# Optimization experiments

Hardware: AMD Instinct MI355X
Metric: run time of the kernel (lower is better)

## Reference

```python
"""Two-layer YOCO-style hybrid decoder trunk (causal).

Layer 0 (self-decoder): sandwich-normed, SiLU-gated dilated sliding-window attention
  with three head groups (window, dilation) = (128,1), (512,4), (2048,16) and
  partial rotary (first quarter of head dims, theta 500000). Group outputs are
  merged per head slot with weights proportional to their softmax denominators.
Shared K/V: from the residual stream after layer 0, one MLA latent (low-rank
  compressed c_kv plus one decoupled rotary key) is computed and up-projected to
  per-head keys / values once; every later layer attends to it.
Layer 1 (cross-decoder): sandwich-normed, SiLU-gated multi-head latent attention
  with its own low-rank query path, attending causally to the shared K/V.

Inputs:  x (BATCH, SEQ, D_MODEL) float32, positions (BATCH, SEQ) int32, weights.
Output:  (BATCH, SEQ, D_MODEL) float32.
"""
import jax, jax.numpy as jnp
from jax import lax

D_MODEL = 1024
BATCH = 32
SEQ = 2048
DEPTH = 2

N_A_LAYERS = DEPTH // 2
N_B_LAYERS = DEPTH - N_A_LAYERS

NORM_EPS = 1e-6

A_WINDOWS = (128, 512, 2048)
A_DILATIONS = (1, 4, 16)
A_GROUPS = 3
A_HEADS = 8
A_HEAD_DIM = 128
A_WIDTH = A_HEADS * A_HEAD_DIM
A_ROT_DIM = A_HEAD_DIM // 4
A_ROPE_THETA = 500000.0
BAND_BLOCK = 128
A_IN_WIDTH = A_GROUPS * 3 * A_WIDTH + A_WIDTH

B_HEADS = 16
B_NOPE = 64
B_ROPE = 32
B_QK_DIM = B_NOPE + B_ROPE
B_VDIM = 64
B_WIDTH = B_HEADS * B_VDIM
B_Q_LORA = 384
B_KV_LORA = 256
B_ROPE_THETA = 10000.0
B_IN_WIDTH = B_Q_LORA + B_WIDTH
ATTN_BLOCK = 128


def rms_norm(x, g):
    xf = x.astype(jnp.float32)
    y = xf * lax.rsqrt(jnp.mean(xf * xf, axis=-1, keepdims=True) + NORM_EPS)
    return (y * g.astype(jnp.float32)).astype(x.dtype)


def rope(x, positions, theta):
    dim = x.shape[-1]
    half = dim // 2
    inv_freq = 1.0 / (theta ** (jnp.arange(half, dtype=jnp.float32) * (2.0 / dim)))
    ang = positions.astype(jnp.float32)[..., None] * inv_freq
    cos = jnp.cos(ang)[:, :, None, :]
    sin = jnp.sin(ang)[:, :, None, :]
    xf = x.astype(jnp.float32)
    x1, x2 = xf[..., :half], xf[..., half:]
    out = jnp.concatenate([x1 * cos - x2 * sin, x2 * cos + x1 * sin], axis=-1)
    return out.astype(x.dtype)


def partial_rope(x, positions):
    return jnp.concatenate(
        [rope(x[..., :A_ROT_DIM], positions, A_ROPE_THETA), x[..., A_ROT_DIM:]], axis=-1)


def dilated_window_attention(q, k, v, window, dilation):
    """Causal dilated window: query t sees t - j*dilation for j = 0..window/dilation.
    Keys are gathered by stride via residue classes mod dilation; inside each class
    the pattern is a dilation-1 window handled with banded query/key blocks.
    q, k, v: (B, T, H, Dh). Returns o (B, T, H, Dh) f32 and lse (B, T, H) f32."""
    B, T, H, Dh = q.shape
    L = T // dilation
    w_sub = window // dilation
    Q = BAND_BLOCK
    nb = -(-L // Q)
    Lp = nb * Q

    def split(a):
        a = a.reshape(B, L, dilation, H, Dh).transpose(0, 2, 1, 3, 4)
        a = jnp.pad(a, ((0, 0), (0, 0), (0, Lp - L), (0, 0), (0, 0)))
        return a.reshape(B, dilation, nb, Q, H, Dh)

    def band(a):
        prev = jnp.pad(a, ((0, 0), (0, 0), (1, 0), (0, 0), (0, 0), (0, 0)))[:, :, :-1]
        return jnp.concatenate([prev, a], axis=3)

    qb = split(q)
    kb = band(split(k))
    vb = band(split(v))
    s = jnp.einsum('brnqhd,brnkhd->brnhqk', qb, kb,
                   preferred_element_type=jnp.float32) * (A_HEAD_DIM ** -0.5)
    qi = jnp.arange(Q)[:, None]
    ki = jnp.arange(2 * Q)[None, :]
    dist = Q + qi - ki
    key_pos = (jnp.arange(nb)[:, None, None] - 1) * Q + ki[None]
    allowed = (dist >= 0)[None] & (dist <= w_sub)[None] & (key_pos >= 0)
    s = jnp.where(allowed[None, None, :, None], s, -jnp.inf)
    m = jnp.max(s, axis=-1, keepdims=True)
    p = jnp.exp(s - m)
    l = jnp.sum(p, axis=-1)
    o = jnp.einsum('brnhqk,brnkhd->brnqhd', p, vb.astype(jnp.float32))
    l_q = l.transpose(0, 1, 2, 4, 3)
    o = o / l_q[..., None]
    lse = (m[..., 0] + jnp.log(l)).transpose(0, 1, 2, 4, 3)
    o = o.reshape(B, dilation, Lp, H, Dh)[:, :, :L].transpose(0, 2, 1, 3, 4).reshape(B, T, H, Dh)
    lse = lse.reshape(B, dilation, Lp, H)[:, :, :L].transpose(0, 2, 1, 3).reshape(B, T, H)
    return o, lse


def mixer_a(h, positions, w_in, w_out):
    B, T, _ = h.shape
    proj = h @ w_in
    qkv = proj[..., :A_GROUPS * 3 * A_WIDTH].reshape(B, T, A_GROUPS, 3, A_HEADS, A_HEAD_DIM)
    z = proj[..., A_GROUPS * 3 * A_WIDTH:]
    outs, lses = [], []
    for g in range(A_GROUPS):
        q = partial_rope(qkv[:, :, g, 0], positions)
        k = partial_rope(qkv[:, :, g, 1], positions)
        v = qkv[:, :, g, 2]
        o, lse = dilated_window_attention(q, k, v, A_WINDOWS[g], A_DILATIONS[g])
        outs.append(o)
        lses.append(lse)
    wts = jax.nn.softmax(jnp.stack(lses, axis=0), axis=0)
    o = jnp.einsum('gbth,gbthd->bthd', wts, jnp.stack(outs, axis=0))
    y = o.reshape(B, T, A_WIDTH).astype(h.dtype) * jax.nn.silu(z)
    return y @ w_out


def shared_latent_kv(h, positions, kv_norm, kv_w_down, kv_latent_norm, kv_w_up):
    B, T, _ = h.shape
    hn = rms_norm(h, kv_norm)
    ckr = hn @ kv_w_down
    c_kv = rms_norm(ckr[..., :B_KV_LORA], kv_latent_norm)
    k_rope = rope(ckr[..., B_KV_LORA:][:, :, None, :], positions, B_ROPE_THETA)
    kv = (c_kv @ kv_w_up).reshape(B, T, B_HEADS, B_NOPE + B_VDIM)
    k = jnp.concatenate(
        [kv[..., :B_NOPE], jnp.broadcast_to(k_rope, (B, T, B_HEADS, B_ROPE))], axis=-1)
    v = kv[..., B_NOPE:]
    return k, v


def causal_block_attention(q, k, v):
    B, T, H, Dq = q.shape
    Dv = v.shape[-1]
    nb = T // ATTN_BLOCK
    q_blocks = q.reshape(B, nb, ATTN_BLOCK, H, Dq).transpose(1, 0, 2, 3, 4)
    k_pos = jnp.arange(T)
    vf = v.astype(jnp.float32)

    def one_block(args):
        qb, idx = args
        s = jnp.einsum('bqhd,bkhd->bhqk', qb, k,
                       preferred_element_type=jnp.float32) * (B_QK_DIM ** -0.5)
        q_pos = idx * ATTN_BLOCK + jnp.arange(ATTN_BLOCK)
        mask = k_pos[None, :] <= q_pos[:, None]
        p = jax.nn.softmax(jnp.where(mask[None, None], s, -jnp.inf), axis=-1)
        return jnp.einsum('bhqk,bkhd->bqhd', p, vf)

    o = lax.map(one_block, (q_blocks, jnp.arange(nb)))
    return o.transpose(1, 0, 2, 3, 4).reshape(B, T, H, Dv)


def mixer_b(h, positions, k, v, w_in, q_norm, w_q_up, w_out):
    B, T, _ = h.shape
    proj = h @ w_in
    c_q = rms_norm(proj[..., :B_Q_LORA], q_norm)
    z = proj[..., B_Q_LORA:]
    q = (c_q @ w_q_up).reshape(B, T, B_HEADS, B_QK_DIM)
    q = jnp.concatenate([q[..., :B_NOPE], rope(q[..., B_NOPE:], positions, B_ROPE_THETA)], axis=-1)
    o = causal_block_attention(q, k, v)
    y = o.reshape(B, T, B_WIDTH).astype(h.dtype) * jax.nn.silu(z)
    return y @ w_out


def setup_inputs(seed: int = 0) -> dict:
    key = jax.random.key(seed)
    ks = jax.random.split(key, 20)
    f32 = jnp.float32

    def w(k, shape, fan_in):
        return jax.random.normal(k, shape, f32) * (fan_in ** -0.5)

    def gain(k, shape):
        return 1.0 + 0.01 * jax.random.normal(k, shape, f32)

    x = jax.random.normal(ks[0], (BATCH, SEQ, D_MODEL), f32)
    offsets = jax.random.randint(ks[1], (BATCH, 1), 0, 4096, dtype=jnp.int32)
    positions = offsets + jnp.arange(SEQ, dtype=jnp.int32)[None, :]
    return {
        "x": x,
        "positions": positions,
        "a_pre_norm": gain(ks[2], (N_A_LAYERS, D_MODEL)),
        "a_w_in": w(ks[3], (N_A_LAYERS, D_MODEL, A_IN_WIDTH), D_MODEL),
        "a_w_out": w(ks[4], (N_A_LAYERS, A_WIDTH, D_MODEL), A_WIDTH),
        "a_post_norm": gain(ks[5], (N_A_LAYERS, D_MODEL)),
        "kv_norm": gain(ks[6], (D_MODEL,)),
        "kv_w_down": w(ks[7], (D_MODEL, B_KV_LORA + B_ROPE), D_MODEL),
        "kv_latent_norm": gain(ks[8], (B_KV_LORA,)),
        "kv_w_up": w(ks[9], (B_KV_LORA, B_HEADS * (B_NOPE + B_VDIM)), B_KV_LORA),
        "b_pre_norm": gain(ks[10], (N_B_LAYERS, D_MODEL)),
        "b_w_in": w(ks[11], (N_B_LAYERS, D_MODEL, B_IN_WIDTH), D_MODEL),
        "b_q_norm": gain(ks[12], (N_B_LAYERS, B_Q_LORA)),
        "b_w_q_up": w(ks[13], (N_B_LAYERS, B_Q_LORA, B_HEADS * B_QK_DIM), B_Q_LORA),
        "b_w_out": w(ks[14], (N_B_LAYERS, B_WIDTH, D_MODEL), B_WIDTH),
        "b_post_norm": gain(ks[15], (N_B_LAYERS, D_MODEL)),
    }


def reference(x, positions, a_pre_norm, a_w_in, a_w_out, a_post_norm,
              kv_norm, kv_w_down, kv_latent_norm, kv_w_up,
              b_pre_norm, b_w_in, b_q_norm, b_w_q_up, b_w_out, b_post_norm):
    h = x
    k_shared = None
    v_shared = None
    for layer in range(DEPTH):
        if layer < N_A_LAYERS:
            i = layer
            y = mixer_a(rms_norm(h, a_pre_norm[i]), positions, a_w_in[i], a_w_out[i])
            h = h + rms_norm(y, a_post_norm[i])
        else:
            if layer == N_A_LAYERS:
                k_shared, v_shared = shared_latent_kv(
                    h, positions, kv_norm, kv_w_down, kv_latent_norm, kv_w_up)
            i = layer - N_A_LAYERS
            y = mixer_b(rms_norm(h, b_pre_norm[i]), positions, k_shared, v_shared,
                        b_w_in[i], b_q_norm[i], b_w_q_up[i], b_w_out[i])
            h = h + rms_norm(y, b_post_norm[i])
    return h
```

## Files before the change

kernel.hip:

```cpp
#include <hip/hip_runtime.h>
#include <hip/hip_cooperative_groups.h>
#include <cstdint>
#include <cstdio>
namespace cg = cooperative_groups;

#define DI __device__ __forceinline__
#define LAS __attribute__((address_space(3)))
typedef unsigned short bf16_t;
typedef short bf16x8 __attribute__((ext_vector_type(8)));
typedef float f32x16 __attribute__((ext_vector_type(16)));
typedef float f32x4 __attribute__((ext_vector_type(4)));
typedef float f32x2 __attribute__((ext_vector_type(2)));
typedef unsigned u32x4 __attribute__((ext_vector_type(4)));
typedef unsigned u32x2 __attribute__((ext_vector_type(2)));
typedef __bf16 bfv2 __attribute__((ext_vector_type(2)));

#define MFMA(a, b, c) __builtin_amdgcn_mfma_f32_32x32x16_bf16((a), (b), (c), 0, 0, 0)

constexpr int T_SEQ = 2048;
constexpr int DM = 1024;
constexpr int NBATCH = 32;
constexpr float QSCALE_A = 0.08838834764831845f * 1.4426950408889634f;
constexpr float QSCALE_B = 0.10206207261596575f * 1.4426950408889634f;
constexpr float LOG2E = 1.4426950408889634f;
// ... 77 lines not shown
DI unsigned xb_ld(unsigned* p)              { return __hip_atomic_load(p, __ATOMIC_RELAXED, __HIP_MEMORY_SCOPE_AGENT); }
DI unsigned xb_add(unsigned* p, unsigned v) { return __hip_atomic_fetch_add(p, v, __ATOMIC_RELAXED, __HIP_MEMORY_SCOPE_AGENT); }
DI unsigned xb_xcc_id() { return (unsigned)__builtin_amdgcn_s_getreg((3 << 11) | 20) & 0xFu; }
#define XB_SPIN(cond, bar) do { unsigned _sp = 0; while (cond) { __builtin_amdgcn_s_sleep(1); \
    if ((++_sp & 255u) == 0u) { if (xb_ld(&(bar)[XB_TMO])) break; if (_sp > XB_SPIN_CAP) { atomicAdd(&(bar)[XB_TMO], 1u); break; } } } } while (0)
struct XcdBarrier { unsigned* bar; unsigned x; volatile LAS unsigned* st; };
DI XcdBarrier xcd_barrier_post(unsigned* bar, volatile LAS unsigned* st) {
    XcdBarrier b; b.bar = bar; b.x = xb_xcc_id(); b.st = st;
    if (threadIdx.x == 0) (void)xb_add(&bar[XB_XCNT(b.x)], 1u);
    return b;
}
DI void xcd_barrier_complete(unsigned* bar, unsigned x, unsigned& nloc, unsigned& nx) {
    const unsigned G = gridDim.x * gridDim.y * gridDim.z;
    unsigned sum, cnt, mine, sp = 0u;
    for (;;) {
        sum = 0u; cnt = 0u; mine = 0u;
#pragma unroll
        for (unsigned j = 0; j < 16; ++j) { const unsigned c = xb_ld(&bar[XB_XCNT(j)]); sum += c; cnt += (c > 0u) ? 1u : 0u; mine = (j == x) ? c : mine; }
        if (sum == G) break;
        __builtin_amdgcn_s_sleep(1);
        if ((++sp & 255u) == 0u) { if (xb_ld(&bar[XB_TMO])) break; if (sp > XB_SPIN_CAP) { atomicAdd(&bar[XB_TMO], 1u); break; } }
    }
    nloc = mine > 0u ? mine : 1u; nx = cnt > 0u ? cnt : 1u;
}
DI void xcd_barrier(const XcdBarrier& b) {
    asm volatile("s_waitcnt vmcnt(0)" ::: "memory");
    __syncthreads();
    if (threadIdx.x == 0) {
        unsigned* bar = b.bar;
        __builtin_amdgcn_s_waitcnt(0);
        unsigned nloc = b.st[0], nx = b.st[1];
        if (nloc == 0u) { xcd_barrier_complete(bar, b.x, nloc, nx); b.st[0] = nloc; b.st[1] = nx; }
        const unsigned old = xb_add(&bar[XB_XSUB(b.x)], 1u);
        const unsigned gen = old / nloc;
        if (old + 1u == (gen + 1u) * nloc) {
            __builtin_amdgcn_fence(__ATOMIC_RELEASE, "agent");
            asm volatile("s_waitcnt vmcnt(0)" ::: "memory");
            const unsigned og = xb_add(&bar[XB_TOP], 1u);
            const unsigned tg = og / nx;
            if (og + 1u == (tg + 1u) * nx) xb_add(&bar[XB_TOPGEN], 1u);
            else XB_SPIN(xb_ld(&bar[XB_TOPGEN]) == tg, bar);
            __builtin_amdgcn_fence(__ATOMIC_ACQUIRE, "agent");
            xb_add(&bar[XB_XGEN(b.x)], 1u);
            asm volatile("s_waitcnt vmcnt(0)" ::: "memory");
        } else {
            XB_SPIN(xb_ld(&bar[XB_XGEN(b.x)]) == gen, bar);
            __builtin_amdgcn_fence(__ATOMIC_ACQUIRE, "agent");
            asm volatile("s_waitcnt vmcnt(0)" ::: "memory");
        }
    }
    __syncthreads();
}

DI void transpose_weight(const float* __restrict__ W, bf16_t* __restrict__ WT, int K, int N, int Npad, const float* __restrict__ gain, char* smem) {
    float (*Tl)[33] = (float (*)[33])smem;
    const int t = tid();
    const int ntk = K >> 6, ntn = Npad >> 5, ntiles = ntk * ntn;
    for (int tile = bidx(); tile < ntiles; tile += gridDim.x) {
        const int kt = tile % ntk, nt = tile / ntk;
        const int k0 = kt << 6, n0 = nt << 5;
        __syncthreads();
        if (t < 256) {
#pragma unroll
            for (int i = 0; i < 2; ++i) {
                const int k = (t >> 3) + 32 * i, n = 4 * (t & 7);
                f32x4 v = {0.f, 0.f, 0.f, 0.f};
                if (n0 + n < N) v = *(const f32x4*)(W + (long)(k0 + k) * N + n0 + n);
                const float gk = gain ? gain[k0 + k] : 1.0f;
                Tl[k][n] = v.x * gk; Tl[k][n + 1] = v.y * gk; Tl[k][n + 2] = v.z * gk; Tl[k][n + 3] = v.w * gk;
            }
        }
        __syncthreads();
        if (t < 256) {
            const int n = t >> 3, c = t & 7;
            float f[8];
#pragma unroll
            for (int j = 0; j < 8; ++j) f[j] = Tl[8 * c + j][n];
            *(u32x4*)(WT + (long)(n0 + n) * K + k0 + 8 * c) = pack8(f);
        }
    }
}

DI int lds_byte(int r, int c) { const int st = (r >> 4) * 2 + (c >> 5), rr = r & 15, cc = c & 31, ob = rr * 64 + cc * 2; return st * 1024 + (ob ^ (((ob >> 9) & 1) << 5)); }
DI void stage_rc(int b, int& R, int& C) { const int st = b / 1024, sb = b % 1024, swz = sb ^ (((sb >> 9) & 1) << 5); R = (st >> 1) * 16 + swz / 64; C = (st & 1) * 32 + (swz % 64) / 2; }
#define GLDS(gp, lp) __builtin_amdgcn_global_load_lds((const unsigned*)(gp), (LAS unsigned*)(lp), 16, 0, 0)
#define HTB 16384
DI void gemm_mainloop(const bf16_t* __restrict__ a0, long aoff1, long aoff2, long aoff3,
                      const bf16_t* __restrict__ bp, long b_stride, int K, char* smem, f32x4 (&acc)[2][2][4][2]) {
    const int t = tid(), lane = t & 63, wid = t >> 6, wr = wid >> 2, wc = wid & 3, fr = lane & 15, fq = lane >> 4;
    LAS char* sl = (LAS char*)smem;
    LAS char* lw = sl + t * 16;
    const int intra = (fr * 64 + fq * 16) ^ ((fr >> 3) << 5);
    const LAS char* ra = sl + wr * 8192 + intra;
    const LAS char* rb = sl + 4 * HTB + wc * 4096 + intra;
#define LAUNDER_OFFS asm volatile("" : "+s"(aoff1), "+s"(aoff2), "+s"(aoff3), "+s"(b_stride))
#define STAGE_A(b, h, kt) do { const long _ko = (long)(kt) * 64; GLDS(a0 + (((h) ? aoff2 : 0L) + _ko), lw + ((b) * 2 + (h)) * HTB); GLDS(a0 + (((h) ? aoff3 : aoff1) + _ko), lw + ((b) * 2 + (h)) * HTB + 8192); } while (0)
#define STAGE_B(b, h, kt) do { const long _ko = (long)(kt) * 64 + (long)((h) * 128) * b_stride; GLDS(bp + _ko, lw + (4 + (b) * 2 + (h)) * HTB); GLDS(bp + (_ko + 64 * b_stride), lw + (4 + (b) * 2 + (h)) * HTB + 8192); } while (0)
#define LDA(dst, b, h) _Pragma("unroll") for (int m = 0; m < 4; ++m) _Pragma("unroll") for (int k = 0; k < 2; ++k) dst[m][k] = *(const LAS bf16x8*)(ra + ((b) * 2 + (h)) * HTB + m * 2048 + k * 1024)
#define LDB(dst, b, h) _Pragma("unroll") for (int n = 0; n < 2; ++n) _Pragma("unroll") for (int k = 0; k < 2; ++k) dst[n][k] = *(const LAS bf16x8*)(rb + ((b) * 2 + (h)) * HTB + n * 2048 + k * 1024)
#define MMA(ai, bj, At, Bt) do { __builtin_amdgcn_s_setprio(1); \
    _Pragma("unroll") for (int m = 0; m < 4; ++m) _Pragma("unroll") for (int n = 0; n < 2; ++n) _Pragma("unroll") for (int k = 0; k < 2; ++k) \
        acc[ai][bj][m][n] = __builtin_amdgcn_mfma_f32_16x16x32_bf16(Bt[n][k], At[m][k], acc[ai][bj][m][n], 0, 0, 0); \
    __builtin_amdgcn_s_setprio(0); } while (0)
#define WAIT_V(n) asm volatile("s_waitcnt vmcnt(" #n ")" ::: "memory")
#define WAIT_L(n) asm volatile("s_waitcnt lgkmcnt(" #n ")" ::: "memory")
#define BAR __builtin_amdgcn_s_barrier()
#define SCHED __builtin_amdgcn_sched_barrier(0)
#pragma unroll
    for (int a = 0; a < 2; ++a)
#pragma unroll
        for (int b = 0; b < 2; ++b)
#pragma unroll
            for (int m = 0; m < 4; ++m)
#pragma unroll
                for (int n = 0; n < 2; ++n) acc[a][b][m][n] = (f32x4){0.f, 0.f, 0.f, 0.f};
    bf16x8 At[4][2], B0[2][2], B1[2][2];
    const int nt = K >> 6;
    STAGE_B(0, 0, 0); STAGE_A(0, 0, 0);
    STAGE_B(0, 1, 0); STAGE_A(0, 1, 0);
    if (wr == 1) BAR;
    WAIT_V(4); BAR;
    STAGE_B(1, 0, 1); STAGE_A(1, 0, 1); STAGE_B(1, 1, 1);
    WAIT_V(6); BAR;
    for (int tt = 0; tt < nt - 2; tt += 2) {
        LAUNDER_OFFS;
        LDB(B0, 0, 0); SCHED; LDA(At, 0, 0); STAGE_A(1, 1, tt + 1);
        WAIT_L(8); BAR; WAIT_L(0); MMA(0, 0, At, B0); BAR; SCHED;
        LDB(B1, 0, 1); STAGE_B(0, 0, tt + 2);
        BAR; WAIT_L(0); MMA(0, 1, At, B1); BAR;
        LDA(At, 0, 1); STAGE_A(0, 0, tt + 2);
        BAR; WAIT_L(0); MMA(1, 0, At, B0); BAR; SCHED;
        STAGE_B(0, 1, tt + 2);
        WAIT_V(6); BAR; MMA(1, 1, At, B1); BAR;
// ... 768 lines not shown
            for (int db = 0; db < NDB; ++db)
#pragma unroll
                for (int i = 0; i < 16; ++i) o[db][i] *= alpha;
            const char* vp = st + KB + q * VS + h * 16;
#pragma unroll
            for (int kb = 0; kb < 4; ++kb) {
                if (k0 + kb * 32 <= qw0 + 31) {
                    u32x4 pa, pb;
                    pa.x = pk2(sc[kb][0], sc[kb][1]);  pa.y = pk2(sc[kb][2], sc[kb][3]);   pa.z = pk2(sc[kb][4], sc[kb][5]);   pa.w = pk2(sc[kb][6], sc[kb][7]);
                    pb.x = pk2(sc[kb][8], sc[kb][9]);  pb.y = pk2(sc[kb][10], sc[kb][11]); pb.z = pk2(sc[kb][12], sc[kb][13]); pb.w = pk2(sc[kb][14], sc[kb][15]);
                    bf16x8 vf[2][NDB];
#pragma unroll
                    for (int gg = 0; gg < 2; ++gg)
#pragma unroll
                        for (int db = 0; db < NDB; ++db) vf[gg][db] = *(const bf16x8*)(vp + db * 32 * VS + (kb * 2 + gg) * 32);
#pragma unroll
                    for (int db = 0; db < NDB; ++db) { o[db] = MFMA(vf[0][db], __builtin_bit_cast(bf16x8, pa), o[db]); o[db] = MFMA(vf[1][db], __builtin_bit_cast(bf16x8, pb), o[db]); }
                }
            }
        }
        if (kt + 1 < ntiles) lwrite(smem + ((kt + 1) & 1) * STAGE);
        __syncthreads();
    }
    const float lt = l + __shfl_xor(l, 32);
    const float inv = 1.0f / lt;
    const int qi = w * 32 + q;
    {
        constexpr int OS = DV * 2 + 16;
        char* orow = smem + qi * OS + 8 * h;
#pragma unroll
        for (int db = 0; db < NDB; ++db)
#pragma unroll
            for (int g = 0; g < 4; ++g) {
                u32x2 v; v.x = pk2(o[db][4 * g] * inv, o[db][4 * g + 1] * inv); v.y = pk2(o[db][4 * g + 2] * inv, o[db][4 * g + 3] * inv);
                *(u32x2*)(orow + (db * 32 + g * 8) * 2) = v;
            }
        __syncthreads();
        const int t2 = tid(), c = t2 & 7;
        const long tok0 = (long)e1 * 2048 + q0;
#pragma unroll
        for (int i = 0; i < 4; ++i) {
            const int rr = (t2 >> 3) + 64 * i;
            float ov[8], zv[8], y[8];
            unpack8(*(const u32x4*)(smem + rr * OS + c * 16), ov);
            unpack8(*(const u32x4*)(p.zb + (tok0 + rr) * DM + e2 * DV + c * 8), zv);
#pragma unroll
            for (int j = 0; j < 8; ++j) y[j] = ov[j] * silu(zv[j]);
            *(u32x4*)(p.y2 + (tok0 + rr) * DM + e2 * DV + c * 8) = pack8(y);
        }
        __syncthreads();
    }
}

DI void attn_unit_b15(const Params& p, char* smem, const bf16_t* __restrict__ Q, const bf16_t* __restrict__ K, const bf16_t* __restrict__ Kr, const bf16_t* __restrict__ Vt,
                      int q0, int ntiles  , int e1, int e2) {
    constexpr int DQK = 96, DV = 64;
    constexpr int KS = DQK * 2 + 16, VS = 144;
    constexpr int KB = 64 * KS, VB = DV * VS, STAGE = KB + VB;
    constexpr int NS = DQK / 16, NDB = DV / 32;
    static_assert(3 * STAGE <= SMEM_BYTES, "attention-B LDS");
    const int t = tid(), lane = t & 63, w = t >> 6, q = lane & 31, h = lane >> 5;
    bf16x8 qf[NS];
    {
        const bf16_t* qp = Q + (long)(w * 32 + q) * DQK + 8 * h;
#pragma unroll
        for (int s = 0; s < NS; ++s) qf[s] = *(const bf16x8*)(qp + 16 * s);
    }
    const int i1 = t + NTHR;
    const int kr0 = t / 12, kc0 = t - kr0 * 12, kr1 = i1 / 12, kc1 = i1 - kr1 * 12;
    const bool has1 = i1 < 768;
    const int vd = t >> 3, vc = t & 7;
    const int vwo = KB + vd * VS + ((vc >> 1) * 16 + 4 * (vc & 1)) * 2;
    u32x4 rk0, rk1, rv0;
    auto gload = [&](int k0) {
        rk0 = kc0 < 8 ? *(const u32x4*)(K + (long)(k0 + kr0) * 64 + kc0 * 8) : *(const u32x4*)(Kr + (long)(k0 + kr0) * 32 + (kc0 - 8) * 8);
        if (has1) rk1 = kc1 < 8 ? *(const u32x4*)(K + (long)(k0 + kr1) * 64 + kc1 * 8) : *(const u32x4*)(Kr + (long)(k0 + kr1) * 32 + (kc1 - 8) * 8);
        rv0 = *(const u32x4*)(Vt + (long)vd * 2048 + k0 + vc * 8);
    };
    auto lwrite = [&](char* st) {
        *(u32x4*)(st + kr0 * KS + kc0 * 16) = rk0;
        if (has1) *(u32x4*)(st + kr1 * KS + kc1 * 16) = rk1;
        u32x2 a = {rv0.x, rv0.y}, b = {rv0.z, rv0.w};
        *(u32x2*)(st + vwo) = a; *(u32x2*)(st + vwo + 16) = b;
    };
    const int qw0 = q0 + w * 32;
    auto qk = [&](const char* st, int k0, f32x16& a0, f32x16& a1) {
#pragma unroll
        for (int i = 0; i < 16; ++i) { a0[i] = 0.f; a1[i] = 0.f; }
        const char* kp = st + q * KS + h * 16;
        bf16x8 kfa[NS], kfb[NS];
#pragma unroll
        for (int s = 0; s < NS; ++s) kfa[s] = *(const bf16x8*)(kp + s * 32);
#pragma unroll
        for (int s = 0; s < NS; ++s) kfb[s] = *(const bf16x8*)(kp + 32 * KS + s * 32);
#pragma unroll
        for (int s = 0; s < NS; ++s) { a0 = MFMA(kfa[s], qf[s], a0); a1 = MFMA(kfb[s], qf[s], a1); }
    };
    auto mask = [&](int k0, f32x16& a0, f32x16& a1) {
        const int qpos = qw0 + q;
#pragma unroll
        for (int i = 0; i < 16; ++i) {
            const int key = k0 + (i & 3) + 8 * (i >> 2) + 4 * h;
            a0[i] = (key <= qpos) ? a0[i] : -INFINITY; a1[i] = (key + 32 <= qpos) ? a1[i] : -INFINITY;
        }
    };
    float m = -1e30f, l = 0.f;
    f32x16 o[NDB];
#pragma unroll
    for (int db = 0; db < NDB; ++db)
#pragma unroll
        for (int i = 0; i < 16; ++i) o[db][i] = 0.f;
    auto finish = [&](const char* st, f32x16& s0, f32x16& s1) {
        float mx = fmaxf(s0[0], s1[0]);
#pragma unroll
        for (int i = 1; i < 16; ++i) mx = fmaxf(mx, fmaxf(s0[i], s1[i]));
        mx = fmaxf(mx, __shfl_xor(mx, 32));
        const float mn = fmaxf(m, mx), alpha = fexp2(m - mn);
        m = mn;
        float ps = 0.f;
#pragma unroll
        for (int i = 0; i < 16; ++i) { s0[i] = fexp2(s0[i] - mn); s1[i] = fexp2(s1[i] - mn); ps += s0[i] + s1[i]; }
        l = l * alpha + ps;
#pragma unroll
        for (int db = 0; db < NDB; ++db)
#pragma unroll
            for (int i = 0; i < 16; ++i) o[db][i] *= alpha;
        const char* vp = st + KB + q * VS + h * 16;
        u32x4 pp[4];
        pp[0].x = pk2(s0[0], s0[1]);  pp[0].y = pk2(s0[2], s0[3]);   pp[0].z = pk2(s0[4], s0[5]);   pp[0].w = pk2(s0[6], s0[7]);
        pp[1].x = pk2(s0[8], s0[9]);  pp[1].y = pk2(s0[10], s0[11]); pp[1].z = pk2(s0[12], s0[13]); pp[1].w = pk2(s0[14], s0[15]);
        pp[2].x = pk2(s1[0], s1[1]);  pp[2].y = pk2(s1[2], s1[3]);   pp[2].z = pk2(s1[4], s1[5]);   pp[2].w = pk2(s1[6], s1[7]);
        pp[3].x = pk2(s1[8], s1[9]);  pp[3].y = pk2(s1[10], s1[11]); pp[3].z = pk2(s1[12], s1[13]); pp[3].w = pk2(s1[14], s1[15]);
        bf16x8 vf[4][NDB];
#pragma unroll
        for (int g = 0; g < 4; ++g)
#pragma unroll
            for (int db = 0; db < NDB; ++db) vf[g][db] = *(const bf16x8*)(vp + db * 32 * VS + g * 32);
#pragma unroll
        for (int g = 0; g < 4; ++g)
#pragma unroll
            for (int db = 0; db < NDB; ++db) o[db] = MFMA(vf[g][db], __builtin_bit_cast(bf16x8, pp[g]), o[db]);
    };
    gload(0); lwrite(smem);
    if (ntiles > 1) gload(64);
    __syncthreads();
    f32x16 c0, c1, n0, n1;
    qk(smem, 0, c0, c1);
    if (63 > qw0) mask(0, c0, c1);
    if (ntiles > 1) lwrite(smem + STAGE);
    __syncthreads();
    for (int kt = 0; kt < ntiles; ++kt) {
        const char* stc = smem + (kt % 3) * STAGE;
        const char* stn = smem + ((kt + 1) % 3) * STAGE;
        const int k0 = kt * 64, k1 = k0 + 64;
        if (kt + 2 < ntiles) gload(k1 + 64);
        __builtin_amdgcn_sched_barrier(0);
        const bool nc = k0 <= qw0 + 31;
        const bool nn = (kt + 1 < ntiles) && (k1 <= qw0 + 31);
        if (nc && nn) {
            qk(stn, k1, n0, n1);
            finish(stc, c0, c1);
        } else if (nc) {
            finish(stc, c0, c1);
        }
        if (nn && (k1 + 63 > qw0)) mask(k1, n0, n1);
        if (kt + 2 < ntiles) lwrite(smem + ((kt + 2) % 3) * STAGE);
        __syncthreads();
#pragma unroll
        for (int i = 0; i < 16; ++i) { c0[i] = n0[i]; c1[i] = n1[i]; }
    }
    const float lt = l + __shfl_xor(l, 32);
    const float inv = 1.0f / lt;
    const int qi = w * 32 + q;
    {
        constexpr int OS = DV * 2 + 16;
        char* orow = smem + qi * OS + 8 * h;
#pragma unroll
        for (int db = 0; db < NDB; ++db)
#pragma unroll
            for (int g = 0; g < 4; ++g) {
                u32x2 v; v.x = pk2(o[db][4 * g] * inv, o[db][4 * g + 1] * inv); v.y = pk2(o[db][4 * g + 2] * inv, o[db][4 * g + 3] * inv);
                *(u32x2*)(orow + (db * 32 + g * 8) * 2) = v;
            }
        __syncthreads();
        const int t2 = tid(), c = t2 & 7;
        const long tok0 = (long)e1 * 2048 + q0;
#pragma unroll
        for (int i = 0; i < 4; ++i) {
            const int rr = (t2 >> 3) + 64 * i;
            float ov[8], zv[8], y[8];
            unpack8(*(const u32x4*)(smem + rr * OS + c * 16), ov);
            unpack8(*(const u32x4*)(p.zb + (tok0 + rr) * DM + e2 * DV + c * 8), zv);
#pragma unroll
            for (int j = 0; j < 8; ++j) y[j] = ov[j] * silu(zv[j]);
            *(u32x4*)(p.y2 + (tok0 + rr) * DM + e2 * DV + c * 8) = pack8(y);
        }
        __syncthreads();
    }
}

DI void phase_attn_b(const Params& p, char* smem) {
    const int CB = p.CB;
    const long nbh = (long)CB * 16, total = nbh * 8;
    for (long L = bidx(); L < total; L += gridDim.x) {
        const long bh = L % nbh; const int qb = 7 - (int)(L / nbh);
        const int bl = (int)(bh >> 4), head = (int)(bh & 15);
        attn_unit_b15(p, smem, p.Qb + (bh * 2048 + qb * 256) * 96, p.Kb + bh * 2048 * 64, p.krope + (long)bl * 2048 * 32, p.VbT + bh * 64 * 2048, qb * 256, 4 * (qb + 1), bl, head);
    }
}

DI void phase_pre(const Params& p, int b0) {
    const int NT = p.CB * 2048;
    const long gt = (long)bidx() * NTHR + tid(), nth = (long)gridDim.x * NTHR;
    for (long idx = gt; idx < (long)NT * 16; idx += nth) {
        const int tokc = (int)(idx >> 4), f = (int)(idx & 15);
        const float ps = (float)p.pos[(long)b0 * 2048 + tokc];
        const float e = (float)f * 0.0625f;
        const float ia = 1.0f / powf(500000.0f, e), ib = 1.0f / powf(10000.0f, e);
        const float aa = ps * ia, ab = ps * ib;
        p.cosA[idx] = cosf(aa); p.sinA[idx] = sinf(aa); p.cosB[idx] = cosf(ab); p.sinB[idx] = sinf(ab);
    }
    const int lane = tid() & 63;
    const int gw = bidx() * 8 + (tid() >> 6), nw = gridDim.x * 8;
    for (int row = gw; row < NT; row += nw) {
        const float* xp = p.x + ((long)b0 * 2048 + row) * DM + lane * 4;
        f32x4 v[4]; float ss = 0.f;
#pragma unroll
        for (int i = 0; i < 4; ++i) { v[i] = *(const f32x4*)(xp + i * 256); ss += v[i].x * v[i].x + v[i].y * v[i].y + v[i].z * v[i].z + v[i].w * v[i].w; }
        ss = wave_sum(ss);
        const float rstd = rsqrtf(ss * (1.0f / 1024.0f) + EPS);
#pragma unroll
        for (int i = 0; i < 4; ++i) {
            const f32x4 g = *(const f32x4*)(p.a_pre + i * 256 + lane * 4);
            u32x2 o; o.x = pk2(v[i].x * rstd * g.x, v[i].y * rstd * g.y); o.y = pk2(v[i].z * rstd * g.z, v[i].w * rstd * g.w);
            *(u32x2*)(p.hn0 + (long)row * DM + i * 256 + lane * 4) = o;
        }
    }
}

DI void phase_merge(const Params& p) {
    const int NT = p.CB * 2048;
    const long gt = (long)bidx() * NTHR + tid(), nth = (long)gridDim.x * NTHR;
    for (long idx = gt; idx < (long)NT * 128; idx += nth) {
        const long tok = idx >> 7; const int c = (int)(idx & 127), head = c >> 4;
        const float l0 = p.La[((long)0 * NT + tok) * 8 + head], l1 = p.La[((long)1 * NT + tok) * 8 + head], l2 = p.La[((long)2 * NT + tok) * 8 + head];
        const float mx = fmaxf(l0, fmaxf(l1, l2));
        float w0 = fexp2(l0 - mx), w1 = fexp2(l1 - mx), w2 = fexp2(l2 - mx);
        const float inv = 1.0f / (w0 + w1 + w2);
        w0 *= inv; w1 *= inv; w2 *= inv;
        float a[8], b[8], cc[8], z[8], y[8];
        unpack8(*(const u32x4*)(p.Oa + ((long)0 * NT + tok) * DM + c * 8), a);
        unpack8(*(const u32x4*)(p.Oa + ((long)1 * NT + tok) * DM + c * 8), b);
        unpack8(*(const u32x4*)(p.Oa + ((long)2 * NT + tok) * DM + c * 8), cc);
        unpack8(*(const u32x4*)(p.Za + tok * DM + c * 8), z);
#pragma unroll
        for (int j = 0; j < 8; ++j) y[j] = (w0 * a[j] + w1 * b[j] + w2 * cc[j]) * silu(z[j]);
        *(u32x4*)(p.hn0 + tok * DM + c * 8) = pack8(y);
    }
}

// ... 76 lines not shown
            if (lane < 48) {
                const f32x4 g0 = *(const f32x4*)(p.b_qn + lane * 8), g1 = *(const f32x4*)(p.b_qn + lane * 8 + 4);
                float o[8] = {f[0] * rstd * g0.x, f[1] * rstd * g0.y, f[2] * rstd * g0.z, f[3] * rstd * g0.w, f[4] * rstd * g1.x, f[5] * rstd * g1.y, f[6] * rstd * g1.z, f[7] * rstd * g1.w};
                *(u32x4*)(p.cqn + (long)row * 384 + lane * 8) = pack8(o);
            }
        }
    }
}

DI void phase_final(const Params& p, int b0) {
    const int NT = p.CB * 2048;
    const int lane = tid() & 63;
    const int gw = bidx() * 8 + (tid() >> 6), nw = gridDim.x * 8;
    for (int row = gw; row < NT; row += nw) {
        const long grow = (long)b0 * 2048 + row;
        float ya[16], yb[16]; float sa = 0.f, sb = 0.f;
#pragma unroll
        for (int i = 0; i < 2; ++i) {
            float f[8], g[8];
            unpack8(*(const u32x4*)(p.Za + (long)row * DM + i * 512 + lane * 8), f);
            unpack8(*(const u32x4*)(p.yB + (long)row * DM + i * 512 + lane * 8), g);
#pragma unroll
            for (int j = 0; j < 8; ++j) { ya[8 * i + j] = f[j]; sa += f[j] * f[j]; yb[8 * i + j] = g[j]; sb += g[j] * g[j]; }
        }
        sa = wave_sum(sa); sb = wave_sum(sb);
        const float ra = rsqrtf(sa * (1.0f / 1024.0f) + EPS), rb = rsqrtf(sb * (1.0f / 1024.0f) + EPS);
#pragma unroll
        for (int i = 0; i < 2; ++i)
#pragma unroll
            for (int k = 0; k < 2; ++k) {
                const int col = i * 512 + lane * 8 + 4 * k;
                const f32x4 xx = *(const f32x4*)(p.x + grow * DM + col), ga = *(const f32x4*)(p.a_post + col), gb = *(const f32x4*)(p.b_post + col);
                f32x4 hh;
                hh.x = (xx.x + ya[8 * i + 4 * k] * ra * ga.x) + yb[8 * i + 4 * k] * rb * gb.x;
                hh.y = (xx.y + ya[8 * i + 4 * k + 1] * ra * ga.y) + yb[8 * i + 4 * k + 1] * rb * gb.y;
                hh.z = (xx.z + ya[8 * i + 4 * k + 2] * ra * ga.z) + yb[8 * i + 4 * k + 2] * rb * gb.z;
                hh.w = (xx.w + ya[8 * i + 4 * k + 3] * ra * ga.w) + yb[8 * i + 4 * k + 3] * rb * gb.w;
                *(f32x4*)(p.out + grow * DM + col) = hh;
            }
    }
}

__global__ void __launch_bounds__(512) yoco_fwd(KParams kp) {
    extern __shared__ __attribute__((aligned(16))) char dsm[];
    char* smem = dsm;
    uint4* xbw = (uint4*)(dsm + SMEM_BYTES);
    if (threadIdx.x == 0) *xbw = make_uint4(0u, 0u, 0u, 0u);
    __syncthreads();
    XcdBarrier bar = xcd_barrier_post(kp.bar, (volatile LAS unsigned*)xbw);
    if (kp.magic == 0x5eed1234) cg::this_grid().sync();

    {
        const Params p = derive(kp);
        transpose_weight(p.a_w_in, p.WaT, 1024, 10240, 10240, nullptr, smem);
        transpose_weight(p.a_w_out, p.WaoT, 1024, 1024, 1024, nullptr, smem);
        transpose_weight(p.kv_w_down, p.WdT, 1024, 288, 288, p.kv_norm, smem);
        transpose_weight(p.b_w_in, p.WdT + 288 * 1024, 1024, 1408, 1504, p.b_pre, smem);
        transpose_weight(p.kv_w_up, p.WkvuT, 256, 2048, 2048, nullptr, smem);
        transpose_weight(p.b_w_q_up, p.WquT, 384, 1536, 1536, p.b_qn, smem);
        transpose_weight(p.b_w_out, p.WboT, 1024, 1024, 1024, nullptr, smem);
    }
#define PH(call) do { const Params p = derive(kp); call; } while (0)
    for (int ch = 0; ch < kp.nchunks; ++ch) {
        const int b0 = ch * kp.CB;
        PH(phase_pre(p, b0));                                        xcd_barrier(bar);
        PH(phase_gemm_a_in(p, smem));                                xcd_barrier(bar);
        PH(phase_attn_a(p, smem));                                   xcd_barrier(bar);
        PH(phase_merge(p));                                          xcd_barrier(bar);
        PH(phase_gemm_plain(p, smem, p.hn0, p.WaoT, p.Za));          xcd_barrier(bar);
        PH(phase_post_a(p, b0));                                     xcd_barrier(bar);
        PH(phase_gemm_down(p, smem));                                xcd_barrier(bar);
        PH(phase_gemm_up(p, smem));                                  xcd_barrier(bar);
        PH(phase_attn_b(p, smem));                                   xcd_barrier(bar);
        PH(phase_gemm_plain(p, smem, p.y2, p.WboT, p.yB));           xcd_barrier(bar);
        PH(phase_final(p, b0));
    }
}

extern "C" void kernel_launch(void* const* d_in, const int* in_sizes, int n_in, void* d_out, int out_size, void* d_ws, size_t ws_size, hipStream_t stream) {
    (void)in_sizes; (void)n_in; (void)out_size;
    static int grid_blocks = 0;
    if (!grid_blocks) {
        int dev = 0, cus = 0, per_cu = 0;
        (void)hipGetDevice(&dev);
        (void)hipDeviceGetAttribute(&cus, hipDeviceAttributeMultiprocessorCount, dev);
        (void)hipFuncSetAttribute((const void*)yoco_fwd, hipFuncAttributeMaxDynamicSharedMemorySize, SMEM_BYTES + 16);
        (void)hipOccupancyMaxActiveBlocksPerMultiprocessor(&per_cu, yoco_fwd, NTHR, SMEM_BYTES + 16);
        if (per_cu > 1) per_cu = 1;
        if (per_cu < 1) per_cu = 1;
        grid_blocks = cus * per_cu;
    }
    KParams p{};
    p.x = (const float*)d_in[0]; p.pos = (const int*)d_in[1]; p.a_pre = (const float*)d_in[2]; p.a_w_in = (const float*)d_in[3];
    p.a_w_out = (const float*)d_in[4]; p.a_post = (const float*)d_in[5]; p.kv_norm = (const float*)d_in[6]; p.kv_w_down = (const float*)d_in[7];
    p.kv_lat = (const float*)d_in[8]; p.kv_w_up = (const float*)d_in[9]; p.b_pre = (const float*)d_in[10]; p.b_w_in = (const float*)d_in[11];
    p.b_qn = (const float*)d_in[12]; p.b_w_q_up = (const float*)d_in[13]; p.b_w_out = (const float*)d_in[14]; p.b_post = (const float*)d_in[15];
    p.out = (float*)d_out;
    char* base = (char*)d_ws;
    p.bar = (unsigned*)base;
    p.wbase = (bf16_t*)(base + 16384);
    const size_t wbytes = ((size_t)10240 * 1024 + 1024 * 1024 + 1792 * 1024 + 2048 * 256 + 1536 * 384 + 1024 * 1024) * 2;
    const size_t fixed = 16384 + wbytes;
    int CB = NBATCH;
    const size_t per_tok = 4 * 64 + 2048 + 2048 + 6144 + 96 + 18432;
    while (CB > 4 && fixed + (size_t)CB * 2048 * per_tok + 65536 > ws_size) CB >>= 1;
    const size_t NT = (size_t)CB * 2048;
    char* c = base + fixed;
    p.tbase = (float*)c; c += NT * 256;
    p.abase = (bf16_t*)c; c += NT * (2048 + 2048 + 6144 + 96);
    p.rbase = (bf16_t*)c;
    p.CB = CB; p.nchunks = NBATCH / CB; p.magic = 0; p.pad = 0;

    (void)hipMemsetAsync(p.bar, 0, 16384, stream);
// ... 5 lines not shown
```

Measured before the change: 3.720 ms.

## Fuse weight transposes into one prefetched pass and swap attention-B unit

Replaces seven sequential weight-transpose calls, which each used only half the threads on 64x32 tiles, with a single flattened work list of 64x128 tiles over all weight matrices. All 512 threads take part, and the global loads for the next tile are issued before the current tile is written out, so load latency overlaps the transpose. Phase attn_b now calls the existing attn_unit_b with 128-key tiles (2*(qb+1)) instead of the deleted 64-key triple-buffered variant. The decode branches add some per-unit scalar overhead, and the WdT padding now follows the fused 1792 width.

New measurement: 3.701 ms. About the same (-0.5%).

```diff
diff --git a/kernel.hip b/kernel.hip
--- a/kernel.hip
+++ b/kernel.hip
@@ -153,33 +153,65 @@
     __syncthreads();
 }
 
-DI void transpose_weight(const float* __restrict__ W, bf16_t* __restrict__ WT, int K, int N, int Npad, const float* __restrict__ gain, char* smem) {
-    float (*Tl)[33] = (float (*)[33])smem;
+struct WUnit { const float* src; const float* gain; bf16_t* dst; int K, ldn, n0, k0; bool valid; };
+DI void wunit_decode(const Params& p, int u, int lane_n4, WUnit& w) {
+    int ntk; const float* W; const float* g = nullptr; bf16_t* D; int N; int K;
+    if (u < 1280)      { ntk = 16; W = p.a_w_in;   D = p.WaT;   N = 10240; K = 1024; }
+    else if (u < 1408) { u -= 1280; ntk = 16; W = p.a_w_out;  D = p.WaoT;  N = 1024; K = 1024; }
+    else if (u < 1632) { u -= 1408; ntk = 16; W = nullptr;    D = p.WdT;   N = 1792; K = 1024; }
+    else if (u < 1696) { u -= 1632; ntk = 4;  W = p.kv_w_up;  D = p.WkvuT; N = 2048; K = 256; }
+    else if (u < 1768) { u -= 1696; ntk = 6;  W = p.b_w_q_up; D = p.WquT;  N = 1536; K = 384; g = p.b_qn; }
+    else               { u -= 1768; ntk = 16; W = p.b_w_out;  D = p.WboT;  N = 1024; K = 1024; }
+    const int kt = u % ntk, nt = u / ntk;
+    w.K = K; w.k0 = kt << 6; w.n0 = nt << 7; w.dst = D; w.gain = g; w.valid = true; w.ldn = N;
+    if (W) { w.src = W + w.n0 + lane_n4; }
+    else {
+        const int n = w.n0 + lane_n4;
+        if (n < 288)       { w.src = p.kv_w_down + n;       w.ldn = 288;  w.gain = p.kv_norm; }
+        else if (n < 1696) { w.src = p.b_w_in + (n - 288);  w.ldn = 1408; w.gain = p.b_pre; }
+        else               { w.src = nullptr; w.valid = false; }
+    }
+}
+DI void transpose_all(const Params& p, char* smem) {
+    constexpr int NUNITS = 1896, TLS = 129;
+    float* Tl = (float*)smem;
     const int t = tid();
-    const int ntk = K >> 6, ntn = Npad >> 5, ntiles = ntk * ntn;
-    for (int tile = bidx(); tile < ntiles; tile += gridDim.x) {
-        const int kt = tile % ntk, nt = tile / ntk;
-        const int k0 = kt << 6, n0 = nt << 5;
-        __syncthreads();
-        if (t < 256) {
-#pragma unroll
-            for (int i = 0; i < 2; ++i) {
-                const int k = (t >> 3) + 32 * i, n = 4 * (t & 7);
-                f32x4 v = {0.f, 0.f, 0.f, 0.f};
-                if (n0 + n < N) v = *(const f32x4*)(W + (long)(k0 + k) * N + n0 + n);
-                const float gk = gain ? gain[k0 + k] : 1.0f;
-                Tl[k][n] = v.x * gk; Tl[k][n + 1] = v.y * gk; Tl[k][n + 2] = v.z * gk; Tl[k][n + 3] = v.w * gk;
-            }
-        }
-        __syncthreads();
-        if (t < 256) {
-            const int n = t >> 3, c = t & 7;
+    const int lk = t >> 5, ln4 = 4 * (t & 31);
+    const int G = gridDim.x;
+    int u = bidx();
+    f32x4 v[4]; float gk[4]; WUnit w;
+    auto issue = [&](int uu) {
+        wunit_decode(p, uu, ln4, w);
+#pragma unroll
+        for (int i = 0; i < 4; ++i) {
+            const int k = w.k0 + lk + 16 * i;
+            v[i] = w.valid ? *(const f32x4*)(w.src + (long)k * w.ldn) : (f32x4){0.f, 0.f, 0.f, 0.f};
+            gk[i] = (w.valid && w.gain) ? w.gain[k] : 1.0f;
+        }
+    };
+    if (u < NUNITS) issue(u);
+    while (u < NUNITS) {
+        const int K = w.K, k0 = w.k0, n0 = w.n0; bf16_t* dst = w.dst;
+        __syncthreads();
+#pragma unroll
+        for (int i = 0; i < 4; ++i) {
+            float* r = Tl + (lk + 16 * i) * TLS + ln4;
+            r[0] = v[i].x * gk[i]; r[1] = v[i].y * gk[i]; r[2] = v[i].z * gk[i]; r[3] = v[i].w * gk[i];
+        }
+        const int un = u + G;
+        if (un < NUNITS) issue(un);
+        __syncthreads();
+#pragma unroll
+        for (int hh = 0; hh < 2; ++hh) {
+            const int n = (t >> 3) + 64 * hh, c = t & 7;
             float f[8];
 #pragma unroll
-            for (int j = 0; j < 8; ++j) f[j] = Tl[8 * c + j][n];
-            *(u32x4*)(WT + (long)(n0 + n) * K + k0 + 8 * c) = pack8(f);
-        }
-    }
+            for (int j = 0; j < 8; ++j) f[j] = Tl[(8 * c + j) * TLS + n];
+            *(u32x4*)(dst + (long)(n0 + n) * K + k0 + 8 * c) = pack8(f);
+        }
+        u = un;
+    }
+    __syncthreads();
 }
 
 DI int lds_byte(int r, int c) { const int st = (r >> 4) * 2 + (c >> 5), rr = r & 15, cc = c & 31, ob = rr * 64 + cc * 2; return st * 1024 + (ob ^ (((ob >> 9) & 1) << 5)); }
@@ -1054,160 +1086,13 @@
     }
 }
 
-DI void attn_unit_b15(const Params& p, char* smem, const bf16_t* __restrict__ Q, const bf16_t* __restrict__ K, const bf16_t* __restrict__ Kr, const bf16_t* __restrict__ Vt,
-                      int q0, int ntiles  , int e1, int e2) {
-    constexpr int DQK = 96, DV = 64;
-    constexpr int KS = DQK * 2 + 16, VS = 144;
-    constexpr int KB = 64 * KS, VB = DV * VS, STAGE = KB + VB;
-    constexpr int NS = DQK / 16, NDB = DV / 32;
-    static_assert(3 * STAGE <= SMEM_BYTES, "attention-B LDS");
-    const int t = tid(), lane = t & 63, w = t >> 6, q = lane & 31, h = lane >> 5;
-    bf16x8 qf[NS];
-    {
-        const bf16_t* qp = Q + (long)(w * 32 + q) * DQK + 8 * h;
-#pragma unroll
-        for (int s = 0; s < NS; ++s) qf[s] = *(const bf16x8*)(qp + 16 * s);
-    }
-    const int i1 = t + NTHR;
-    const int kr0 = t / 12, kc0 = t - kr0 * 12, kr1 = i1 / 12, kc1 = i1 - kr1 * 12;
-    const bool has1 = i1 < 768;
-    const int vd = t >> 3, vc = t & 7;
-    const int vwo = KB + vd * VS + ((vc >> 1) * 16 + 4 * (vc & 1)) * 2;
-    u32x4 rk0, rk1, rv0;
-    auto gload = [&](int k0) {
-        rk0 = kc0 < 8 ? *(const u32x4*)(K + (long)(k0 + kr0) * 64 + kc0 * 8) : *(const u32x4*)(Kr + (long)(k0 + kr0) * 32 + (kc0 - 8) * 8);
-        if (has1) rk1 = kc1 < 8 ? *(const u32x4*)(K + (long)(k0 + kr1) * 64 + kc1 * 8) : *(const u32x4*)(Kr + (long)(k0 + kr1) * 32 + (kc1 - 8) * 8);
-        rv0 = *(const u32x4*)(Vt + (long)vd * 2048 + k0 + vc * 8);
-    };
-    auto lwrite = [&](char* st) {
-        *(u32x4*)(st + kr0 * KS + kc0 * 16) = rk0;
-        if (has1) *(u32x4*)(st + kr1 * KS + kc1 * 16) = rk1;
-        u32x2 a = {rv0.x, rv0.y}, b = {rv0.z, rv0.w};
-        *(u32x2*)(st + vwo) = a; *(u32x2*)(st + vwo + 16) = b;
-    };
-    const int qw0 = q0 + w * 32;
-    auto qk = [&](const char* st, int k0, f32x16& a0, f32x16& a1) {
-#pragma unroll
-        for (int i = 0; i < 16; ++i) { a0[i] = 0.f; a1[i] = 0.f; }
-        const char* kp = st + q * KS + h * 16;
-        bf16x8 kfa[NS], kfb[NS];
-#pragma unroll
-        for (int s = 0; s < NS; ++s) kfa[s] = *(const bf16x8*)(kp + s * 32);
-#pragma unroll
-        for (int s = 0; s < NS; ++s) kfb[s] = *(const bf16x8*)(kp + 32 * KS + s * 32);
-#pragma unroll
-        for (int s = 0; s < NS; ++s) { a0 = MFMA(kfa[s], qf[s], a0); a1 = MFMA(kfb[s], qf[s], a1); }
-    };
-    auto mask = [&](int k0, f32x16& a0, f32x16& a1) {
-        const int qpos = qw0 + q;
-#pragma unroll
-        for (int i = 0; i < 16; ++i) {
-            const int key = k0 + (i & 3) + 8 * (i >> 2) + 4 * h;
-            a0[i] = (key <= qpos) ? a0[i] : -INFINITY; a1[i] = (key + 32 <= qpos) ? a1[i] : -INFINITY;
-        }
-    };
-    float m = -1e30f, l = 0.f;
-    f32x16 o[NDB];
-#pragma unroll
-    for (int db = 0; db < NDB; ++db)
-#pragma unroll
-        for (int i = 0; i < 16; ++i) o[db][i] = 0.f;
-    auto finish = [&](const char* st, f32x16& s0, f32x16& s1) {
-        float mx = fmaxf(s0[0], s1[0]);
-#pragma unroll
-        for (int i = 1; i < 16; ++i) mx = fmaxf(mx, fmaxf(s0[i], s1[i]));
-        mx = fmaxf(mx, __shfl_xor(mx, 32));
-        const float mn = fmaxf(m, mx), alpha = fexp2(m - mn);
-        m = mn;
-        float ps = 0.f;
-#pragma unroll
-        for (int i = 0; i < 16; ++i) { s0[i] = fexp2(s0[i] - mn); s1[i] = fexp2(s1[i] - mn); ps += s0[i] + s1[i]; }
-        l = l * alpha + ps;
-#pragma unroll
-        for (int db = 0; db < NDB; ++db)
-#pragma unroll
-            for (int i = 0; i < 16; ++i) o[db][i] *= alpha;
-        const char* vp = st + KB + q * VS + h * 16;
-        u32x4 pp[4];
-        pp[0].x = pk2(s0[0], s0[1]);  pp[0].y = pk2(s0[2], s0[3]);   pp[0].z = pk2(s0[4], s0[5]);   pp[0].w = pk2(s0[6], s0[7]);
-        pp[1].x = pk2(s0[8], s0[9]);  pp[1].y = pk2(s0[10], s0[11]); pp[1].z = pk2(s0[12], s0[13]); pp[1].w = pk2(s0[14], s0[15]);
-        pp[2].x = pk2(s1[0], s1[1]);  pp[2].y = pk2(s1[2], s1[3]);   pp[2].z = pk2(s1[4], s1[5]);   pp[2].w = pk2(s1[6], s1[7]);
-        pp[3].x = pk2(s1[8], s1[9]);  pp[3].y = pk2(s1[10], s1[11]); pp[3].z = pk2(s1[12], s1[13]); pp[3].w = pk2(s1[14], s1[15]);
-        bf16x8 vf[4][NDB];
-#pragma unroll
-        for (int g = 0; g < 4; ++g)
-#pragma unroll
-            for (int db = 0; db < NDB; ++db) vf[g][db] = *(const bf16x8*)(vp + db * 32 * VS + g * 32);
-#pragma unroll
-        for (int g = 0; g < 4; ++g)
-#pragma unroll
-            for (int db = 0; db < NDB; ++db) o[db] = MFMA(vf[g][db], __builtin_bit_cast(bf16x8, pp[g]), o[db]);
-    };
-    gload(0); lwrite(smem);
-    if (ntiles > 1) gload(64);
-    __syncthreads();
-    f32x16 c0, c1, n0, n1;
-    qk(smem, 0, c0, c1);
-    if (63 > qw0) mask(0, c0, c1);
-    if (ntiles > 1) lwrite(smem + STAGE);
-    __syncthreads();
-    for (int kt = 0; kt < ntiles; ++kt) {
-        const char* stc = smem + (kt % 3) * STAGE;
-        const char* stn = smem + ((kt + 1) % 3) * STAGE;
-        const int k0 = kt * 64, k1 = k0 + 64;
-        if (kt + 2 < ntiles) gload(k1 + 64);
-        __builtin_amdgcn_sched_barrier(0);
-        const bool nc = k0 <= qw0 + 31;
-        const bool nn = (kt + 1 < ntiles) && (k1 <= qw0 + 31);
-        if (nc && nn) {
-            qk(stn, k1, n0, n1);
-            finish(stc, c0, c1);
-        } else if (nc) {
-            finish(stc, c0, c1);
-        }
-        if (nn && (k1 + 63 > qw0)) mask(k1, n0, n1);
-        if (kt + 2 < ntiles) lwrite(smem + ((kt + 2) % 3) * STAGE);
-        __syncthreads();
-#pragma unroll
-        for (int i = 0; i < 16; ++i) { c0[i] = n0[i]; c1[i] = n1[i]; }
-    }
-    const float lt = l + __shfl_xor(l, 32);
-    const float inv = 1.0f / lt;
-    const int qi = w * 32 + q;
-    {
-        constexpr int OS = DV * 2 + 16;
-        char* orow = smem + qi * OS + 8 * h;
-#pragma unroll
-        for (int db = 0; db < NDB; ++db)
-#pragma unroll
-            for (int g = 0; g < 4; ++g) {
-                u32x2 v; v.x = pk2(o[db][4 * g] * inv, o[db][4 * g + 1] * inv); v.y = pk2(o[db][4 * g + 2] * inv, o[db][4 * g + 3] * inv);
-                *(u32x2*)(orow + (db * 32 + g * 8) * 2) = v;
-            }
-        __syncthreads();
-        const int t2 = tid(), c = t2 & 7;
-        const long tok0 = (long)e1 * 2048 + q0;
-#pragma unroll
-        for (int i = 0; i < 4; ++i) {
-            const int rr = (t2 >> 3) + 64 * i;
-            float ov[8], zv[8], y[8];
-            unpack8(*(const u32x4*)(smem + rr * OS + c * 16), ov);
-            unpack8(*(const u32x4*)(p.zb + (tok0 + rr) * DM + e2 * DV + c * 8), zv);
-#pragma unroll
-            for (int j = 0; j < 8; ++j) y[j] = ov[j] * silu(zv[j]);
-            *(u32x4*)(p.y2 + (tok0 + rr) * DM + e2 * DV + c * 8) = pack8(y);
-        }
-        __syncthreads();
-    }
-}
-
 DI void phase_attn_b(const Params& p, char* smem) {
     const int CB = p.CB;
     const long nbh = (long)CB * 16, total = nbh * 8;
     for (long L = bidx(); L < total; L += gridDim.x) {
         const long bh = L % nbh; const int qb = 7 - (int)(L / nbh);
         const int bl = (int)(bh >> 4), head = (int)(bh & 15);
-        attn_unit_b15(p, smem, p.Qb + (bh * 2048 + qb * 256) * 96, p.Kb + bh * 2048 * 64, p.krope + (long)bl * 2048 * 32, p.VbT + bh * 64 * 2048, qb * 256, 4 * (qb + 1), bl, head);
+        attn_unit_b(p, smem, p.Qb + (bh * 2048 + qb * 256) * 96, p.Kb + bh * 2048 * 64, p.krope + (long)bl * 2048 * 32, p.VbT + bh * 64 * 2048, qb * 256, 2 * (qb + 1), bl, head);
     }
 }
 
@@ -1390,13 +1275,7 @@
 
     {
         const Params p = derive(kp);
-        transpose_weight(p.a_w_in, p.WaT, 1024, 10240, 10240, nullptr, smem);
-        transpose_weight(p.a_w_out, p.WaoT, 1024, 1024, 1024, nullptr, smem);
-        transpose_weight(p.kv_w_down, p.WdT, 1024, 288, 288, p.kv_norm, smem);
-        transpose_weight(p.b_w_in, p.WdT + 288 * 1024, 1024, 1408, 1504, p.b_pre, smem);
-        transpose_weight(p.kv_w_up, p.WkvuT, 256, 2048, 2048, nullptr, smem);
-        transpose_weight(p.b_w_q_up, p.WquT, 384, 1536, 1536, p.b_qn, smem);
-        transpose_weight(p.b_w_out, p.WboT, 1024, 1024, 1024, nullptr, smem);
+        transpose_all(p, smem);
     }
 #define PH(call) do { const Params p = derive(kp); call; } while (0)
     for (int ch = 0; ch < kp.nchunks; ++ch) {
```
